# Performance work log

Hardware: AMD Instinct MI355X
Metric: run time of the kernel (lower is better)

The kernel has to match this reference:

```python
"""Hybrid YOCO-style decoder trunk: short gated-conv layers, then dilated sliding-window attention layers.

The first DEPTH//2 layers use the LFM2-style short gated convolution mixer. The residual stream after the
last of these layers (including its channel mixer) is RMS-normalised once and projected to a single K/V,
which every later dilated-attention layer reads; those layers project only their own queries.
Dilated attention (LongNet mixture of dilations, causal): each head evaluates three (window, dilation)
branches (128,1), (512,4), (2048,16). Each branch attends to keys at distances 0, d, 2d, ... <= window,
gathered by stride. The branches are merged with weights equal to their softmax denominators. A T5
relative-position bias (32 log buckets per head, one table shared by all attention layers) is added to
every logit, using the true token distance.
Every layer ends with a gated MLP that has a causal depthwise width-3 convolution between the
up-projection and the SiLU gate. Pre-RMSNorm before each sub-layer, plain residual adds, final RMSNorm.

Input  x: (BATCH, SEQ, D_MODEL) float32
Output  : (BATCH, SEQ, D_MODEL)
"""
import math
import jax, jax.numpy as jnp
from jax import lax

D_MODEL = 1024
BATCH = 16
SEQ = 4096
DEPTH = 2

N_HEADS = 16
HEAD_DIM = D_MODEL // N_HEADS
D_FF = ((8 * D_MODEL // 3) + 255) // 256 * 256
CONV_WIDTH = 3
DILATED_BRANCHES = ((128, 1), (512, 4), (2048, 16))
BLOCK = 128
REL_BUCKETS = 32
REL_MAX_DISTANCE = 2048
N_A_LAYERS = DEPTH // 2
N_B_LAYERS = DEPTH - N_A_LAYERS
RMS_EPS = 1e-6


def rmsnorm(x, g):
    xf = x.astype(jnp.float32)
    y = xf * lax.rsqrt(jnp.mean(xf * xf, axis=-1, keepdims=True) + RMS_EPS)
    return (y * g.astype(jnp.float32)).astype(x.dtype)


def causal_dwconv(x, w, b=None):
    """Causal depthwise conv over positions. x: (B, S, C), w: (CONV_WIDTH, C), tap k reads x[t-(W-1)+k]."""
    S = x.shape[1]
    xp = jnp.pad(x, ((0, 0), (CONV_WIDTH - 1, 0), (0, 0)))
    y = xp[:, 0:S] * w[0]
    for tap in range(1, CONV_WIDTH):
        y = y + xp[:, tap:tap + S] * w[tap]
    if b is not None:
        y = y + b
    return y


def t5_bucket(dist):
    """Unidirectional T5 relative-position bucket for non-negative distances (query - key)."""
    max_exact = REL_BUCKETS // 2
    n = jnp.maximum(dist, 0)
    nf = jnp.maximum(n, max_exact).astype(jnp.float32)
    large = max_exact + (jnp.log(nf / max_exact) / math.log(REL_MAX_DISTANCE / max_exact)
                         * (REL_BUCKETS - max_exact)).astype(jnp.int32)
    large = jnp.minimum(large, REL_BUCKETS - 1)
    return jnp.where(n < max_exact, n, large)


def short_conv_mixer(xn, w_in, conv_w, w_out):
    """y = W_out( B * conv3( C * h ) ), with [B | C | h] = one combined projection of xn."""
    b_gate, c_gate, h = jnp.split(xn @ w_in, 3, axis=-1)
    return (b_gate * causal_dwconv(c_gate * h, conv_w)) @ w_out


def conv_ffn(xn, w_up, conv_w, conv_b, w_down):
    """Gated MLP with a causal depthwise conv between the up-projection and the activation."""
    u = causal_dwconv(xn @ w_up, conv_w, conv_b)
    g, up = jnp.split(u, 2, axis=-1)
    return (jax.nn.silu(g) * up) @ w_down


def dilated_branch(q, k, v, rel_bias, window, dilation):
    """One causal (window, dilation) branch.

    q, k, v: (B, S, H, Dh). Position t attends to t - j*dilation for j = 0..window//dilation.
    Keys are gathered by stride: positions are split into `dilation` residue classes, and each class
    runs a banded causal attention of width window//dilation.
    Returns the unnormalised numerator (B,S,H,Dh), the denominator (B,S,H) and the row max (B,S,H).
    """
    B, S, H, Dh = q.shape
    P = BLOCK
    W = window // dilation
    L = S // dilation
    Lp = -(-L // P) * P
    nb = Lp // P

    def to_sub(t):
        return t.reshape(B, L, dilation, H, Dh).transpose(2, 0, 1, 3, 4)

    def to_blocks(t):
        return (t.reshape(dilation, B, nb, P, H, Dh).transpose(0, 2, 1, 3, 4, 5)
                .reshape(dilation * nb, B, P, H, Dh))

    qs = jnp.pad(to_sub(q), ((0, 0), (0, 0), (0, Lp - L), (0, 0), (0, 0)))
    ks = jnp.pad(to_sub(k), ((0, 0), (0, 0), (P, Lp - L), (0, 0), (0, 0)))
    vs = jnp.pad(to_sub(v), ((0, 0), (0, 0), (P, Lp - L), (0, 0), (0, 0)))
    q_blk = to_blocks(qs)
    k_prev, k_cur = to_blocks(ks[:, :, :Lp]), to_blocks(ks[:, :, P:])
    v_prev, v_cur = to_blocks(vs[:, :, :Lp]), to_blocks(vs[:, :, P:])
    blk_idx = jnp.tile(jnp.arange(nb, dtype=jnp.int32), dilation)

    qi = jnp.arange(P, dtype=jnp.int32)[:, None]
    kc = jnp.arange(2 * P, dtype=jnp.int32)[None, :]
    delta = qi + P - kc
    band = (delta >= 0) & (delta <= W)
    bias = rel_bias[t5_bucket(delta * dilation)].astype(jnp.float32).transpose(2, 0, 1)
    scale = HEAD_DIM ** -0.5

    def block_fn(args):
        qb, kp, kcur, vp, vcur, j = args
        kw = jnp.concatenate([kp, kcur], axis=1).astype(jnp.float32)
        vw = jnp.concatenate([vp, vcur], axis=1).astype(jnp.float32)
        s = jnp.einsum('bqhd,bkhd->bhqk', qb.astype(jnp.float32), kw) * scale + bias
        valid = band & ((j * P + kc - P) >= 0)
        s = jnp.where(valid, s, -jnp.inf)
        m = jnp.max(s, axis=-1)
        p = jnp.exp(s - m[..., None])
        den = jnp.sum(p, axis=-1)
        num = jnp.einsum('bhqk,bkhd->bqhd', p, vw)
        return num, den.transpose(0, 2, 1), m.transpose(0, 2, 1)

    num, den, mx = lax.map(block_fn, (q_blk, k_prev, k_cur, v_prev, v_cur, blk_idx))

    def from_blocks(t):
        t = t.reshape((dilation, nb, B, P) + t.shape[3:])
        t = jnp.moveaxis(jnp.moveaxis(t, 0, 3), 0, 1)
        t = t.reshape((B, Lp, dilation) + t.shape[4:])[:, :L]
        return t.reshape((B, S) + t.shape[3:])

    return from_blocks(num), from_blocks(den), from_blocks(mx)


def dilated_attention(xn, w_q, w_o, k, v, rel_bias):
    """Mixture-of-dilations attention against the shared K/V, merged by softmax denominators."""
    B, S, _ = xn.shape
    q = (xn @ w_q).reshape(B, S, N_HEADS, HEAD_DIM)
    branches = [dilated_branch(q, k, v, rel_bias, w, d) for (w, d) in DILATED_BRANCHES]
    m_all = jnp.max(jnp.stack([br[2] for br in branches]), axis=0)
    num_tot = jnp.zeros(q.shape, jnp.float32)
    den_tot = jnp.zeros(m_all.shape, jnp.float32)
    for num, den, mx in branches:
        wgt = jnp.exp(mx - m_all)
        num_tot = num_tot + wgt[..., None] * num
        den_tot = den_tot + wgt * den
    out = (num_tot / den_tot[..., None]).astype(xn.dtype).reshape(B, S, D_MODEL)
    return out @ w_o


def setup_inputs(seed: int = 0) -> dict:
    key = jax.random.key(seed)
    ks = jax.random.split(key, 17)
    f32 = jnp.float32
    D, F = D_MODEL, D_FF

    def nrm(k, shape, scale):
        return jax.random.normal(k, shape, f32) * scale

    def gain(k, shape):
        return 1.0 + 0.02 * jax.random.normal(k, shape, f32)

    return {
        "x": nrm(ks[0], (BATCH, SEQ, D), 1.0),
        "a_norm": gain(ks[1], (N_A_LAYERS, D)),
        "a_w_in": nrm(ks[2], (N_A_LAYERS, D, 3 * D), D ** -0.5),
        "a_conv": nrm(ks[3], (N_A_LAYERS, CONV_WIDTH, D), CONV_WIDTH ** -0.5),
        "a_w_out": nrm(ks[4], (N_A_LAYERS, D, D), D ** -0.5),
        "kv_norm": gain(ks[5], (D,)),
        "w_kv": nrm(ks[6], (D, 2 * D), D ** -0.5),
        "b_norm": gain(ks[7], (N_B_LAYERS, D)),
        "b_w_q": nrm(ks[8], (N_B_LAYERS, D, D), D ** -0.5),
        "b_w_o": nrm(ks[9], (N_B_LAYERS, D, D), D ** -0.5),
        "rel_bias": nrm(ks[10], (REL_BUCKETS, N_HEADS), 0.5),
        "ffn_norm": gain(ks[11], (DEPTH, D)),
        "ffn_w_up": nrm(ks[12], (DEPTH, D, 2 * F), D ** -0.5),
        "ffn_conv": nrm(ks[13], (DEPTH, CONV_WIDTH, 2 * F), CONV_WIDTH ** -0.5),
        "ffn_conv_b": nrm(ks[14], (DEPTH, 2 * F), 0.02),
        "ffn_w_down": nrm(ks[15], (DEPTH, F, D), F ** -0.5),
        "final_norm": gain(ks[16], (D,)),
    }


def reference(x, a_norm, a_w_in, a_conv, a_w_out, kv_norm, w_kv, b_norm, b_w_q, b_w_o, rel_bias,
              ffn_norm, ffn_w_up, ffn_conv, ffn_conv_b, ffn_w_down, final_norm):
    B, S, _ = x.shape
    h = x
    k = v = None
    for l in range(DEPTH):
        if l < N_A_LAYERS:
            h = h + short_conv_mixer(rmsnorm(h, a_norm[l]), a_w_in[l], a_conv[l], a_w_out[l])
        else:
            j = l - N_A_LAYERS
            h = h + dilated_attention(rmsnorm(h, b_norm[j]), b_w_q[j], b_w_o[j], k, v, rel_bias)
        h = h + conv_ffn(rmsnorm(h, ffn_norm[l]), ffn_w_up[l], ffn_conv[l], ffn_conv_b[l], ffn_w_down[l])
        if l == N_A_LAYERS - 1:
            k_flat, v_flat = jnp.split(rmsnorm(h, kv_norm) @ w_kv, 2, axis=-1)
            k = k_flat.reshape(B, S, N_HEADS, HEAD_DIM)
            v = v_flat.reshape(B, S, N_HEADS, HEAD_DIM)
    return rmsnorm(h, final_norm)
```

## Files before the change

### kernel.hip

```cpp
#include <hip/hip_runtime.h>
#include <hip/hip_cooperative_groups.h>
#include <cstdio>
#include <cstdint>
namespace cg = cooperative_groups;

constexpr int DM = 1024, NB = 16, SEQ = 4096, MT = NB * SEQ  , NH = 16, HD = 64, FF = 2816, FF2 = 2 * FF;
constexpr float RMS_EPS = 1e-6f;
constexpr float LOG2E = 1.4426950408889634f;

namespace pg8 {
#define PG8_LAS __attribute__((address_space(3)))
typedef unsigned short bf16_t;
typedef short bf16x8 __attribute__((ext_vector_type(8)));
typedef float f32x4 __attribute__((ext_vector_type(4)));
typedef unsigned u32x4 __attribute__((ext_vector_type(4)));
constexpr int BM = 256, BK = 64, HALF = 128, HTB = HALF * BK * 2  , STAGE_BYTES = 8 * HTB, NXCD = 8, WGM = 8;

__host__ __device__ __forceinline__ int lds_byte(int r, int c) { const int st = (r >> 4) * 2 + (c >> 5), rr = r & 15, cc = c & 31, ob = rr * 64 + cc * 2; return st * 1024 + (ob ^ (((ob >> 9) & 1) << 5)); }
__host__ __device__ __forceinline__ void stage_rc(int b, int& R, int& C) { const int st = b / 1024, sb = b % 1024, swz = sb ^ (((sb >> 9) & 1) << 5); R = (st >> 1) * 16 + swz / 64; C = (st & 1) * 32 + (swz % 64) / 2; }
__host__ __device__ __forceinline__ int perm32(int rho) { const int n = rho >> 4, i = rho & 15; return 8 * (i >> 2) + 4 * n + (i & 3); }

struct Unit { int pm, pn; };
struct Gemm { const bf16_t* A; const bf16_t* Bt; int M, N, K; };

// ... 397 lines not shown
#pragma unroll
    for (int j = 0; j < 6; ++j) { const int c = tid + 512 * j; int l = lb + (c >> 3); l = l < 0 ? 0 : l; const unsigned off = ((unsigned)l << lsh) + (unsigned)(c & 7) * 8u;
        P.k[j] = *(const u32x4*)(Kp + off); P.v[j] = *(const u32x4*)(Vp + off); }
}

template <bool FINAL>
__device__ __forceinline__ void attn_phase(lds_u8* lds, const Bufs& B) {
    int tid_ = threadIdx.x; asm volatile("" : "+v"(tid_));
    const int tid = tid_, lane = tid & 63, q = lane & 31, hi = lane >> 5; const int wid = __builtin_amdgcn_readfirstlane(tid >> 6);
    const int G = gridDim.x;
    const int nmine = unit_count<FINAL>(G); int ui = 0; if (nmine <= 0) return;
    ATT_LAS float* tb = (ATT_LAS float*)(lds + LDS_TB); ATT_LAS float* BT = (ATT_LAS float*)(lds + LDS_BT);
    Unit u = decode<FINAL>(0, G); Pre P; prefetch(P, u, B, tid, wid, q, hi);
    bf16x8 qn[4];
    if (!FINAL) { const size_t qt0 = (size_t)(u.b * NH + u.h) * SEQ + (size_t)(u.l0 + 32 * wid + q) * u.dil + u.res;
#pragma unroll
      for (int ks = 0; ks < 4; ++ks) qn[ks] = *(const bf16x8*)(B.Q + qt0 * HD + ks * 16 + hi * 8); }
    int tkey = -1;
    const int kbase = LDS_K + (32 * wid + q) * KROWB + hi * 16;
    const int g = lane >> 4, i16 = lane & 15;
    const int vbase = LDS_V + (32 * wid + 4 * (g >> 1) + (i16 >> 2)) * 64 + (16 * (g & 1) + 4 * (i16 & 3)) * 2;
    for (;;) {
        if (u.h * 32 + u.dil != tkey) { tkey = u.h * 32 + u.dil;
            if (tid < 129) tb[tid] = B.rel_bias[t5_bucket(tid * u.dil) * NH + u.h] * LOG2E;
            __syncthreads();
#pragma unroll
            for (int i = 0; i < 10; ++i) { const int idx = tid + 512 * i, j = idx & 3, ln = (idx >> 2) & 63, gq = (idx >> 8) & 3, kb = idx >> 10;
                const int delta = 128 - 32 * kb + (ln & 31) - (j + 8 * gq + 4 * (ln >> 5));
                BT[idx] = (delta >= 0 && delta <= 128) ? tb[delta < 0 ? 0 : (delta > 128 ? 128 : delta)] : NEG_BIG; }
#pragma unroll
            for (int i = 0; i < 2; ++i) BT[5 * 1024 + tid + 512 * i] = NEG_BIG; }
        const Unit cu = u; const int qpos = (cu.l0 + 32 * wid + q) * cu.dil + cu.res;
        const size_t qhm = (size_t)(cu.b * NH + cu.h) * SEQ + qpos;
        const size_t qtok = (size_t)cu.b * SEQ + qpos; const int hoff = cu.h * HD;
        bf16x8 qf[4];
#pragma unroll
        for (int ks = 0; ks < 4; ++ks) qf[ks] = FINAL ? *(const bf16x8*)(B.Q + qhm * HD + ks * 16 + hi * 8) : qn[ks];
#pragma unroll
        for (int j = 0; j < 6; ++j) { const int c = tid + 512 * j, row = c >> 3, ch = c & 7;
            *(ATT_LAS u32x4*)(lds + LDS_K + row * KROWB + ch * 16) = P.k[j];
            *(ATT_LAS u32x4*)(lds + LDS_V + (ch >> 2) * VBLK + row * 64 + (ch & 3) * 16) = P.v[j]; }
        __syncthreads();
        const bool has_next = ui + 1 < nmine;
        if (has_next) { u = decode<FINAL>(ui + 1, G); prefetch(P, u, B, tid, wid, q, hi); }
        const int kb0 = (cu.l0 == 0) ? (4 - wid > 0 ? 4 - wid : 0) : 0;
        f32x16 s[5];
#pragma unroll
        for (int kb = 0; kb < 5; ++kb) {
            if (!FINAL) {
                const int tsel = __builtin_amdgcn_readfirstlane(kb >= kb0 ? kb : 5);
#pragma unroll
                for (int gq = 0; gq < 4; ++gq) { const f32x4 t = *(const ATT_LAS f32x4*)(BT + ((tsel * 4 + gq) * 64 + lane) * 4);
                    s[kb][4 * gq] = t[0]; s[kb][4 * gq + 1] = t[1]; s[kb][4 * gq + 2] = t[2]; s[kb][4 * gq + 3] = t[3]; }
#pragma unroll
                for (int ks = 0; ks < 4; ++ks) { const bf16x8 kf = *(const ATT_LAS bf16x8*)(lds + kbase + kb * 32 * KROWB + ks * 32);
                    s[kb] = __builtin_amdgcn_mfma_f32_32x32x16_bf16(kf, qf[ks], s[kb], 0, 0, 0); }
            } else if (kb >= kb0) {
#pragma unroll
                for (int gq = 0; gq < 4; ++gq) { const f32x4 t = *(const ATT_LAS f32x4*)(BT + ((kb * 4 + gq) * 64 + lane) * 4); s[kb][4 * gq] = t[0]; s[kb][4 * gq + 1] = t[1]; s[kb][4 * gq + 2] = t[2]; s[kb][4 * gq + 3] = t[3]; }
#pragma unroll
                for (int ks = 0; ks < 4; ++ks) { const bf16x8 kf = *(const ATT_LAS bf16x8*)(lds + kbase + kb * 32 * KROWB + ks * 32);
                    s[kb] = __builtin_amdgcn_mfma_f32_32x32x16_bf16(kf, qf[ks], s[kb], 0, 0, 0); }
            } else {
#pragma unroll
                for (int r = 0; r < 16; ++r) s[kb][r] = NEG_BIG;
            }
        }
        float mx = NEG_BIG;
#pragma unroll
        for (int kb = 0; kb < 5; ++kb)
#pragma unroll
            for (int r = 0; r < 16; ++r) mx = fmaxf(mx, s[kb][r]);
        mx = fmaxf(mx, __shfl_xor(mx, 32));
        float lsum = 0.f; f32x16 o0 = {}, o1 = {};
        f32x2 st1 = {0.f, 0.f}, st2 = {0.f, 0.f}; u32x2 xa[4][2], xb[4][2];
#pragma unroll
        for (int kb = 0; kb < 5; ++kb) {
            if (!FINAL || kb >= kb0) {
#pragma unroll
                for (int r = 0; r < 16; ++r) { s[kb][r] = __builtin_amdgcn_exp2f(s[kb][r] - mx); lsum += s[kb][r]; }
                u32x4 pw0, pw1;
                pw0.x = cvtpk(s[kb][0], s[kb][1]); pw0.y = cvtpk(s[kb][2], s[kb][3]); pw0.z = cvtpk(s[kb][4], s[kb][5]); pw0.w = cvtpk(s[kb][6], s[kb][7]);
                pw1.x = cvtpk(s[kb][8], s[kb][9]); pw1.y = cvtpk(s[kb][10], s[kb][11]); pw1.z = cvtpk(s[kb][12], s[kb][13]); pw1.w = cvtpk(s[kb][14], s[kb][15]);
                const bf16x8 p0 = __builtin_bit_cast(bf16x8, pw0), p1 = __builtin_bit_cast(bf16x8, pw1);
#pragma unroll
                for (int db = 0; db < 2; ++db) {
                    const int a = vbase + db * VBLK + kb * 32 * 64;
                    const v4i16 a0 = __builtin_amdgcn_ds_read_tr16_b64_v4i16((ATT_LAS v4i16*)(lds + a));
                    const v4i16 a1 = __builtin_amdgcn_ds_read_tr16_b64_v4i16((ATT_LAS v4i16*)(lds + a + 8 * 64));
                    const v4i16 a2 = __builtin_amdgcn_ds_read_tr16_b64_v4i16((ATT_LAS v4i16*)(lds + a + 16 * 64));
                    const v4i16 a3 = __builtin_amdgcn_ds_read_tr16_b64_v4i16((ATT_LAS v4i16*)(lds + a + 24 * 64));
                    const bf16x8 v0 = (bf16x8){a0[0], a0[1], a0[2], a0[3], a1[0], a1[1], a1[2], a1[3]};
                    const bf16x8 v1 = (bf16x8){a2[0], a2[1], a2[2], a2[3], a3[0], a3[1], a3[2], a3[3]};
                    if (db == 0) { o0 = __builtin_amdgcn_mfma_f32_32x32x16_bf16(v0, p0, o0, 0, 0, 0); o0 = __builtin_amdgcn_mfma_f32_32x32x16_bf16(v1, p1, o0, 0, 0, 0); }
                    else         { o1 = __builtin_amdgcn_mfma_f32_32x32x16_bf16(v0, p0, o1, 0, 0, 0); o1 = __builtin_amdgcn_mfma_f32_32x32x16_bf16(v1, p1, o1, 0, 0, 0); }
                }
            }
            if (kb == 2) __builtin_amdgcn_sched_barrier(0);
            if (FINAL && kb == 2) {
            st1 = *(const f32x2*)(B.STa + qhm * 2); st2 = *(const f32x2*)(B.STb + qhm * 2);
            const size_t ooff = qhm * HD + 4 * hi;
#pragma unroll
            for (int gq = 0; gq < 4; ++gq)
#pragma unroll
                for (int db = 0; db < 2; ++db) { xa[gq][db] = *(const u32x2*)(B.Oa + ooff + 32 * db + 8 * gq); xb[gq][db] = *(const u32x2*)(B.Ob + ooff + 32 * db + 8 * gq); }
            }
            if (!FINAL && kb == 2 && has_next) { const size_t qt1 = (size_t)(u.b * NH + u.h) * SEQ + (size_t)(u.l0 + 32 * wid + q) * u.dil + u.res;
#pragma unroll
                for (int ks = 0; ks < 4; ++ks) qn[ks] = *(const bf16x8*)(B.Q + qt1 * HD + ks * 16 + hi * 8); }
        }
        const float l_tot = lsum + __shfl_xor(lsum, 32);
        if (!FINAL) {
            const float inv = 1.0f / l_tot;
            bf16_t* op = (cu.dil == 1 ? B.Oa : B.Ob) + qhm * HD + 4 * hi;
#pragma unroll
            for (int gq = 0; gq < 4; ++gq) {
                u32x2 w0, w1; w0.x = cvtpk(o0[4 * gq] * inv, o0[4 * gq + 1] * inv); w0.y = cvtpk(o0[4 * gq + 2] * inv, o0[4 * gq + 3] * inv);
                w1.x = cvtpk(o1[4 * gq] * inv, o1[4 * gq + 1] * inv); w1.y = cvtpk(o1[4 * gq + 2] * inv, o1[4 * gq + 3] * inv);
                *(u32x2*)(op + 8 * gq) = w0; *(u32x2*)(op + 32 + 8 * gq) = w1; }
            if (hi == 0) *(f32x2*)((cu.dil == 1 ? B.STa : B.STb) + qhm * 2) = (f32x2){mx, l_tot};
        } else {
            const f32x2 s1 = st1, s2 = st2;
            const float m_all = fmaxf(fmaxf(s1.x, s2.x), mx);
            const float e1 = s1.y * __builtin_amdgcn_exp2f(s1.x - m_all), e2 = s2.y * __builtin_amdgcn_exp2f(s2.x - m_all), e3 = __builtin_amdgcn_exp2f(mx - m_all);
            const float inv = 1.0f / (e1 + e2 + e3 * l_tot);
            const float c1 = e1 * inv, c2 = e2 * inv, c3 = e3 * inv;
            const size_t ooff = qtok * DM + hoff + 4 * hi;
#pragma unroll
            for (int gq = 0; gq < 4; ++gq) {
#pragma unroll
                for (int db = 0; db < 2; ++db) {
                    const u32x2 x1 = xa[gq][db], x2 = xb[gq][db];
                    const float a0 = db == 0 ? o0[4 * gq] : o1[4 * gq], a1 = db == 0 ? o0[4 * gq + 1] : o1[4 * gq + 1], a2 = db == 0 ? o0[4 * gq + 2] : o1[4 * gq + 2], a3 = db == 0 ? o0[4 * gq + 3] : o1[4 * gq + 3];
                    u32x2 w; w.x = cvtpk(c1 * bf_lo(x1.x) + c2 * bf_lo(x2.x) + c3 * a0, c1 * bf_hi(x1.x) + c2 * bf_hi(x2.x) + c3 * a1);
                    w.y = cvtpk(c1 * bf_lo(x1.y) + c2 * bf_lo(x2.y) + c3 * a2, c1 * bf_hi(x1.y) + c2 * bf_hi(x2.y) + c3 * a3);
                    *(u32x2*)(B.Oout + ooff + 32 * db + 8 * gq) = w; } }
        }
        __syncthreads();
        if (!has_next) break;
        ++ui;
    }
}
}

#define LAS __attribute__((address_space(3)))
typedef unsigned short bf16;
typedef unsigned v4u __attribute__((ext_vector_type(4)));
typedef unsigned v2u __attribute__((ext_vector_type(2)));
typedef float f32x4 __attribute__((ext_vector_type(4)));
constexpr int NWAVES = 8, NTHREADS = 512;
constexpr size_t MiB = 1u << 20;
constexpr size_t WS_SS = 0;
constexpr size_t WS_E = 4 * MiB;
constexpr size_t WS_ST = 28 * MiB;
constexpr size_t WS_WIN = 48 * MiB, WS_WOUT = 54 * MiB, WS_WUP0 = 56 * MiB, WS_WUP1 = 67 * MiB, WS_WD0 = 78 * MiB, WS_WD1 = 84 * MiB, WS_WQKV = 90 * MiB, WS_WO = 96 * MiB;
constexpr size_t WS_XN = 128 * MiB;
constexpr size_t WS_BIG = 256 * MiB;
constexpr size_t WS_O = 640 * MiB;
constexpr size_t WS_O2 = 768 * MiB;
constexpr size_t WS_OF = 896 * MiB;
constexpr size_t WS_END = 1024 * MiB;
constexpr int LDS_RING = 131072, LDS_X = LDS_RING, LDS_BYTES = LDS_RING + 24576;

__device__ __forceinline__ unsigned f2bf(float f) { unsigned u = __builtin_bit_cast(unsigned, f); return (u + 0x7fffu + ((u >> 16) & 1u)) >> 16; }
__device__ __forceinline__ unsigned pk2(float lo, float hi) { return f2bf(lo) | (f2bf(hi) << 16); }
__device__ __forceinline__ float bflo(unsigned w) { return __builtin_bit_cast(float, w << 16); }
__device__ __forceinline__ float bfhi(unsigned w) { return __builtin_bit_cast(float, w & 0xffff0000u); }
__device__ __forceinline__ float wave_sum(float v) {
#pragma unroll
    for (int o = 1; o < 64; o <<= 1) v += __shfl_xor(v, o);
    return v;
}
__device__ __forceinline__ void transpose_item(const float* W, int K, int N, const float* gain, bf16* WT, int k0, int n0, int drow0, LAS float* scr, int lane) {
    float wv[32];
#pragma unroll
    for (int i = 0; i < 32; ++i) wv[i] = W[(size_t)(k0 + 2 * i + (lane >> 5)) * N + n0 + (lane & 31)];
#pragma unroll
    for (int i = 0; i < 32; ++i) { const int kk = 2 * i + (lane >> 5); const float gk = gain ? gain[k0 + kk] : 1.0f; scr[kk * 33 + (lane & 31)] = wv[i] * gk; }
    asm volatile("s_waitcnt lgkmcnt(0)" ::: "memory");
    const int c = lane & 7;
#pragma unroll
    for (int j = 0; j < 4; ++j) { const int n = (lane >> 3) + 8 * j; const LAS float* s = scr + (8 * c) * 33 + n;
        v4u o; o.x = pk2(s[0 * 33], s[1 * 33]); o.y = pk2(s[2 * 33], s[3 * 33]); o.z = pk2(s[4 * 33], s[5 * 33]); o.w = pk2(s[6 * 33], s[7 * 33]);
        *(v4u*)(WT + (size_t)(drow0 + n) * K + k0 + 8 * c) = o; }
    asm volatile("s_waitcnt lgkmcnt(0)" ::: "memory");
}
template <int MODE> __device__ __forceinline__ int dest_row(int n0) {
    if (MODE == 0) return n0;
    if (MODE == 1) { if (n0 < DM) return n0; const int part = (n0 - DM) / DM  , j = (n0 - DM) % DM; return DM + (j / 128) * 256 + part * 128 + (j % 128); }
    { const int part = n0 / FF, j = n0 % FF; return (j / 128) * 256 + part * 128 + (j % 128); }
}
template <int MODE> __device__ __forceinline__ void convert_matrix(const float* W, int K, int N, const float* gain, bf16* WT, int row_off, LAS float* scr, int gw, int ngw, int lane) {
    const int nblk = N / 32, items = (K / 64) * nblk;
    for (int it = gw; it < items; it += ngw) { const int kb = it / nblk, nb = it % nblk; transpose_item(W, K, N, gain, WT, 64 * kb, 32 * nb, row_off + dest_row<MODE>(32 * nb), scr, lane); }
}

struct Args {
    const float* x; const float* a_norm; const float* a_w_in; const float* a_conv; const float* a_w_out; const float* kv_norm; const float* w_kv; const float* b_norm; const float* b_w_q; const float* b_w_o;
    const float* rel_bias; const float* ffn_norm; const float* ffn_w_up; const float* ffn_conv; const float* ffn_conv_b; const float* ffn_w_down; const float* final_norm;
    float* out; unsigned char* ws;
};

template <class Epi> __device__ __forceinline__ void run_gemm(LAS unsigned char* lds, const bf16* A, const bf16* Bt, int N, int K, const Epi& E) {
    pg8::Gemm g{A, Bt, MT, N, K}; pg8::StaticOrder S; S.init(MT, N, (int)gridDim.x, (int)blockIdx.x);
    pg8::gemm_phase<Epi, pg8::StaticOrder, true, true>(lds, lds + LDS_X, g, S, E);
}

__device__ __forceinline__ void ffn_fixup(const float* E, const float* cw, const float* cb, bf16* ACT, int gtid, int gthreads) {
    const int per = FF / 4, total = 256 * per;
    for (int it = gtid; it < total; it += gthreads) { const int pm = it / per, a = (it % per) * 4;
        if ((pm & 15) == 0) continue;
        const int pn = a >> 7, j7 = a & 127, eg = 256 * pn + j7;
        const float* Ec = E + (size_t)pm * 4 * FF2; const float* Ep = E + (size_t)(pm - 1) * 4 * FF2;
        f32x4 uu[2][2];
#pragma unroll
        for (int part = 0; part < 2; ++part) { const int e = eg + part * 128, oc = part * FF + a;
            const f32x4 w0 = *(const f32x4*)(cw + oc), w1 = *(const f32x4*)(cw + FF2 + oc), w2 = *(const f32x4*)(cw + 2 * FF2 + oc), bb = *(const f32x4*)(cb + oc);
            const f32x4 r0 = *(const f32x4*)(Ec + e), r1 = *(const f32x4*)(Ec + FF2 + e), pm2 = *(const f32x4*)(Ep + 2 * FF2 + e), pm1 = *(const f32x4*)(Ep + 3 * FF2 + e);
            uu[part][0] = w2 * r0 + w1 * pm1 + w0 * pm2 + bb; uu[part][1] = w2 * r1 + w1 * r0 + w0 * pm1 + bb; }
#pragma unroll
        for (int j = 0; j < 2; ++j) { f32x4 o;
#pragma unroll
            for (int i = 0; i < 4; ++i) o[i] = pg8::silu_f(uu[0][j][i]) * uu[1][j][i];
            v2u w; w.x = pk2(o[0], o[1]); w.y = pk2(o[2], o[3]); *(v2u*)(ACT + (size_t)(pm * 256 + j) * FF + a) = w; }
    }
}

#ifndef DUP_MASK
#define DUP_MASK 0
#endif
#define PH(k) for (int rep_ = 0; rep_ < 1 + ((DUP_MASK >> (k)) & 1); ++rep_)
#define a (*ap_)
__global__ void __launch_bounds__(NTHREADS, 2) yoco_fwd(Args a_unused) {
    extern __shared__ __attribute__((aligned(16))) unsigned char lds_raw[];
    LAS unsigned char* lds = (LAS unsigned char*)lds_raw;
    cg::grid_group grid = cg::this_grid();
    typedef const __attribute__((address_space(4))) Args* ArgsP;
    const ArgsP ap0 = (ArgsP)__builtin_amdgcn_kernarg_segment_ptr();
#define PHASE_ARGS() ArgsP ap_ = ap0; asm volatile("" : "+s"(ap_)); unsigned char* ws = ap_->ws; \
    int tid_ = threadIdx.x; asm volatile("" : "+v"(tid_)); const int tid = tid_, lane = tid & 63, wave = __builtin_amdgcn_readfirstlane(tid >> 6); \
    const int G = gridDim.x, gw = blockIdx.x * NWAVES + wave, ngw = G * NWAVES, gtid = blockIdx.x * NTHREADS + tid, gthreads = G * NTHREADS; (void)lane; (void)gw; (void)ngw; (void)gtid; (void)gthreads; \
    float* SS1 = (float*)(ws + WS_SS); float* SS2 = SS1 + 4 * MT; float* SS3 = SS2 + 4 * MT; float* SS4 = SS3 + 4 * MT; \
    float* EB = (float*)(ws + WS_E); float* ST1 = (float*)(ws + WS_ST); float* ST2 = ST1 + (size_t)MT * NH * 2; \
    bf16 *Win_t = (bf16*)(ws + WS_WIN), *Wout_t = (bf16*)(ws + WS_WOUT), *Wup0_t = (bf16*)(ws + WS_WUP0), *Wup1_t = (bf16*)(ws + WS_WUP1), *Wd0_t = (bf16*)(ws + WS_WD0), *Wd1_t = (bf16*)(ws + WS_WD1), \
         *Wqkv_t = (bf16*)(ws + WS_WQKV), *Wo_t = (bf16*)(ws + WS_WO); \
    bf16* XN = (bf16*)(ws + WS_XN); bf16* Bg = (bf16*)(ws + WS_BIG); bf16* CH = Bg + (size_t)MT * DM; bf16* Y = CH + (size_t)MT * DM; bf16* ACT = Bg; \
    bf16 *Qb = Bg, *Kb = CH, *Vb = Y; bf16* Ob = (bf16*)(ws + WS_O); bf16* O1 = Ob; bf16* O2 = (bf16*)(ws + WS_O2); bf16* OF = (bf16*)(ws + WS_OF); (void)OF; \
    (void)SS1; (void)SS2; (void)SS3; (void)SS4; (void)EB; (void)ST1; (void)ST2; (void)Win_t; (void)Wout_t; (void)Wup0_t; (void)Wup1_t; (void)Wd0_t; (void)Wd1_t; (void)Wqkv_t; (void)Wo_t; \
    (void)XN; (void)Bg; (void)CH; (void)Y; (void)ACT; (void)Qb; (void)Kb; (void)Vb; (void)Ob; (void)O1; (void)O2;

    PH(0) { PHASE_ARGS()
        LAS float* scr = (LAS float*)(lds + wave * 16384);
        convert_matrix<1>(a.a_w_in, DM, 3 * DM, nullptr, Win_t, 0, scr, gw, ngw, lane);
        convert_matrix<0>(a.a_w_out, DM, DM, nullptr, Wout_t, 0, scr, gw, ngw, lane);
        convert_matrix<2>(a.ffn_w_up, DM, FF2, a.ffn_norm, Wup0_t, 0, scr, gw, ngw, lane);
        convert_matrix<2>(a.ffn_w_up + (size_t)DM * FF2, DM, FF2, a.ffn_norm + DM, Wup1_t, 0, scr, gw, ngw, lane);
        convert_matrix<0>(a.ffn_w_down, FF, DM, nullptr, Wd0_t, 0, scr, gw, ngw, lane);
        convert_matrix<0>(a.ffn_w_down + (size_t)FF * DM, FF, DM, nullptr, Wd1_t, 0, scr, gw, ngw, lane);
        convert_matrix<0>(a.b_w_q, DM, DM, a.b_norm, Wqkv_t, 0, scr, gw, ngw, lane);
        convert_matrix<0>(a.w_kv, DM, 2 * DM, a.kv_norm, Wqkv_t, DM, scr, gw, ngw, lane);
        convert_matrix<0>(a.b_w_o, DM, DM, nullptr, Wo_t, 0, scr, gw, ngw, lane);
        for (int m = gw; m < MT; m += 2 * ngw) {
            const int m1 = m + ngw;
            const bool two = m1 < MT;
            const f32x4* xr0 = (const f32x4*)(a.x + (size_t)m * DM) + lane; const f32x4* xr1 = (const f32x4*)(a.x + (size_t)(two ? m1 : m) * DM) + lane;
            f32x4 v0[4], v1[4]; float s0 = 0.f, s1 = 0.f;
#pragma unroll
            for (int j = 0; j < 4; ++j) { v0[j] = xr0[64 * j]; v1[j] = xr1[64 * j]; }
#pragma unroll
            for (int j = 0; j < 4; ++j) { s0 += (v0[j].x * v0[j].x + v0[j].y * v0[j].y) + (v0[j].z * v0[j].z + v0[j].w * v0[j].w); s1 += (v1[j].x * v1[j].x + v1[j].y * v1[j].y) + (v1[j].z * v1[j].z + v1[j].w * v1[j].w); }
            const float r0 = __builtin_amdgcn_rsqf(wave_sum(s0) * (1.0f / DM) + RMS_EPS), r1 = __builtin_amdgcn_rsqf(wave_sum(s1) * (1.0f / DM) + RMS_EPS);
            v2u* o0 = (v2u*)(XN + (size_t)m * DM) + lane; v2u* o1 = (v2u*)(XN + (size_t)m1 * DM) + lane;
#pragma unroll
            for (int j = 0; j < 4; ++j) { const f32x4 gn = ((const f32x4*)a.a_norm)[lane + 64 * j];
                v2u w; w.x = pk2(v0[j].x * r0 * gn.x, v0[j].y * r0 * gn.y); w.y = pk2(v0[j].z * r0 * gn.z, v0[j].w * r0 * gn.w); o0[64 * j] = w;
                if (two) { v2u w1; w1.x = pk2(v1[j].x * r1 * gn.x, v1[j].y * r1 * gn.y); w1.y = pk2(v1[j].z * r1 * gn.z, v1[j].w * r1 * gn.w); o1[64 * j] = w1; } }
        }
    }
    grid.sync();
    PH(1) { PHASE_ARGS() pg8::EpiWin E{Bg, CH}; run_gemm(lds, XN, Win_t, 3 * DM, DM, E); }
    grid.sync();
    PH(2) { PHASE_ARGS()
        const int total = (MT / 8) * (DM / 8);
        const float* cw = a.a_conv;
        for (int it = gtid; it < total; it += gthreads) { const int cg8 = (it % (DM / 8)) * 8, t0 = (it / (DM / 8)) * 8;
            float w0[8], w1[8], w2[8];
#pragma unroll
            for (int i = 0; i < 8; ++i) { w0[i] = cw[cg8 + i]; w1[i] = cw[DM + cg8 + i]; w2[i] = cw[2 * DM + cg8 + i]; }
            float p2[8], p1[8];
            if ((t0 & (SEQ - 1)) == 0) {
#pragma unroll
                for (int i = 0; i < 8; ++i) { p2[i] = 0.f; p1[i] = 0.f; }
            } else { const v4u a2 = *(const v4u*)(CH + (size_t)(t0 - 2) * DM + cg8), a1 = *(const v4u*)(CH + (size_t)(t0 - 1) * DM + cg8);
                p2[0] = bflo(a2.x); p2[1] = bfhi(a2.x); p2[2] = bflo(a2.y); p2[3] = bfhi(a2.y); p2[4] = bflo(a2.z); p2[5] = bfhi(a2.z); p2[6] = bflo(a2.w); p2[7] = bfhi(a2.w);
                p1[0] = bflo(a1.x); p1[1] = bfhi(a1.x); p1[2] = bflo(a1.y); p1[3] = bfhi(a1.y); p1[4] = bflo(a1.z); p1[5] = bfhi(a1.z); p1[6] = bflo(a1.w); p1[7] = bfhi(a1.w); }
            v4u c4a[8], b4a[8];
#pragma unroll
            for (int t = 0; t < 8; ++t) { const size_t off = (size_t)(t0 + t) * DM + cg8; c4a[t] = *(const v4u*)(CH + off); b4a[t] = *(const v4u*)(Bg + off); }
#pragma unroll
            for (int t = 0; t < 8; ++t) { const size_t off = (size_t)(t0 + t) * DM + cg8; const v4u c4 = c4a[t], b4 = b4a[t];
                float c[8], bgt[8], y[8];
                c[0] = bflo(c4.x); c[1] = bfhi(c4.x); c[2] = bflo(c4.y); c[3] = bfhi(c4.y); c[4] = bflo(c4.z); c[5] = bfhi(c4.z); c[6] = bflo(c4.w); c[7] = bfhi(c4.w);
                bgt[0] = bflo(b4.x); bgt[1] = bfhi(b4.x); bgt[2] = bflo(b4.y); bgt[3] = bfhi(b4.y); bgt[4] = bflo(b4.z); bgt[5] = bfhi(b4.z); bgt[6] = bflo(b4.w); bgt[7] = bfhi(b4.w);
#pragma unroll
                for (int i = 0; i < 8; ++i) { y[i] = bgt[i] * (w2[i] * c[i] + w1[i] * p1[i] + w0[i] * p2[i]); p2[i] = p1[i]; p1[i] = c[i]; }
                v4u o; o.x = pk2(y[0], y[1]); o.y = pk2(y[2], y[3]); o.z = pk2(y[4], y[5]); o.w = pk2(y[6], y[7]); *(v4u*)(Y + off) = o; }
        }
    }
    grid.sync();
    PH(3) { PHASE_ARGS() pg8::EpiRes<true> E{a.x, XN, SS1}; run_gemm(lds, Y, Wout_t, DM, DM, E); }
    grid.sync();
    PH(4) { PHASE_ARGS() pg8::EpiFfnUp E{ACT, EB, SS1, a.ffn_conv, a.ffn_conv_b}; run_gemm(lds, XN, Wup0_t, FF2, DM, E); }
    grid.sync();
    PH(5) { PHASE_ARGS() ffn_fixup(EB, a.ffn_conv, a.ffn_conv_b, ACT, gtid, gthreads); }
    grid.sync();
    PH(6) { PHASE_ARGS() pg8::EpiRes<false> E{nullptr, XN, SS2}; run_gemm(lds, ACT, Wd0_t, DM, FF, E); }
    grid.sync();
    PH(7) { PHASE_ARGS() pg8::EpiQKV E{Qb, SS2, 0.125f * LOG2E}; run_gemm(lds, XN, Wqkv_t, 3 * DM, DM, E); }
    grid.sync();
    PH(8) { PHASE_ARGS()
        att::Bufs B{Qb, Kb, Vb, a.rel_bias, O1, O2, ST1, ST2, OF};
        att::attn_phase<false>(lds, B);
    }
    grid.sync();
    PH(9) { PHASE_ARGS()
        att::Bufs B{Qb, Kb, Vb, a.rel_bias, O1, O2, ST1, ST2, OF};
        att::attn_phase<true>(lds, B);
    }
    grid.sync();
    PH(10) { PHASE_ARGS() pg8::EpiRes<false> E{nullptr, XN, SS3}; run_gemm(lds, OF, Wo_t, DM, DM, E); }
    grid.sync();
    PH(11) { PHASE_ARGS() pg8::EpiFfnUp E{ACT, EB, SS3, a.ffn_conv + 3 * FF2, a.ffn_conv_b + FF2}; run_gemm(lds, XN, Wup1_t, FF2, DM, E); }
    grid.sync();
    PH(12) { PHASE_ARGS() ffn_fixup(EB, a.ffn_conv + 3 * FF2, a.ffn_conv_b + FF2, ACT, gtid, gthreads); }
    grid.sync();
    PH(13) { PHASE_ARGS() pg8::EpiRes<false> E{nullptr, XN, SS4}; run_gemm(lds, ACT, Wd1_t, DM, FF, E); }
    grid.sync();
    PH(14) { PHASE_ARGS() for (int m0 = gw; m0 < MT; m0 += 4 * ngw) {
        v4u hb[4][2]; float rs[4];
#pragma unroll
        for (int r = 0; r < 4; ++r) { const int m = m0 + r * ngw < MT ? m0 + r * ngw : m0; const v4u* hr = (const v4u*)(XN + (size_t)m * DM) + lane; hb[r][0] = hr[0]; hb[r][1] = hr[64]; rs[r] = pg8::row_rstd(SS4, m); }
#pragma unroll
        for (int r = 0; r < 4; ++r) { const int m = m0 + r * ngw; if (m < MT) { f32x4* xr = (f32x4*)(a.out + (size_t)m * DM);
#pragma unroll
            for (int j = 0; j < 2; ++j) { const v4u h = hb[r][j]; const int c = (lane + 64 * j) * 8; const float s = rs[r];
                const f32x4 g0 = *(const f32x4*)(a.final_norm + c), g1 = *(const f32x4*)(a.final_norm + c + 4);
                xr[(c >> 2)] = (f32x4){bflo(h.x) * s * g0.x, bfhi(h.x) * s * g0.y, bflo(h.y) * s * g0.z, bfhi(h.y) * s * g0.w};
                xr[(c >> 2) + 1] = (f32x4){bflo(h.z) * s * g1.x, bfhi(h.z) * s * g1.y, bflo(h.w) * s * g1.z, bfhi(h.w) * s * g1.w}; } } }
    } }
}

#undef a
extern "C" void kernel_launch(void* const* d_in, const int* in_sizes, int n_in, void* d_out, int out_size, void* d_ws, size_t ws_size, hipStream_t stream) {
    static int grid = 0;
    if (grid == 0) {
        if (n_in != 17 || in_sizes[0] != MT * DM || out_size != MT * DM || ws_size < WS_END) { fprintf(stderr, "kernel_launch: unexpected shapes (n_in %d, in0 %d, out %d, ws %zu)\n", n_in, n_in > 0 ? in_sizes[0] : -1, out_size, ws_size); grid = -1; return; }
        int dev = 0, cus = 0, per_cu = 0;
        hipGetDevice(&dev); hipDeviceGetAttribute(&cus, hipDeviceAttributeMultiprocessorCount, dev);
        if (hipFuncSetAttribute((const void*)yoco_fwd, hipFuncAttributeMaxDynamicSharedMemorySize, LDS_BYTES) != hipSuccess) { fprintf(stderr, "kernel_launch: hipFuncSetAttribute failed\n"); grid = -1; return; }
        if (hipOccupancyMaxActiveBlocksPerMultiprocessor(&per_cu, (const void*)yoco_fwd, NTHREADS, LDS_BYTES) != hipSuccess || per_cu < 1) { fprintf(stderr, "kernel_launch: occupancy query says %d\n", per_cu); per_cu = 1; }
        (void)hipGetLastError();
        grid = cus * 1;
    }
    if (grid < 0) return;
    Args a{};
    a.x = (const float*)d_in[0]; a.a_norm = (const float*)d_in[1]; a.a_w_in = (const float*)d_in[2]; a.a_conv = (const float*)d_in[3]; a.a_w_out = (const float*)d_in[4];
    a.kv_norm = (const float*)d_in[5]; a.w_kv = (const float*)d_in[6]; a.b_norm = (const float*)d_in[7]; a.b_w_q = (const float*)d_in[8]; a.b_w_o = (const float*)d_in[9];
    a.rel_bias = (const float*)d_in[10]; a.ffn_norm = (const float*)d_in[11]; a.ffn_w_up = (const float*)d_in[12]; a.ffn_conv = (const float*)d_in[13]; a.ffn_conv_b = (const float*)d_in[14];
    a.ffn_w_down = (const float*)d_in[15]; a.final_norm = (const float*)d_in[16];
    a.out = (float*)d_out; a.ws = (unsigned char*)d_ws;
    void* args[] = {&a};
    hipError_t e = hipLaunchCooperativeKernel((const void*)yoco_fwd, dim3(grid), dim3(NTHREADS), args, LDS_BYTES, stream);
    if (e != hipSuccess) fprintf(stderr, "cooperative launch failed: %s (grid %d)\n", hipGetErrorString(e), grid);
}
```

Measured before the change: 4.363 ms.

## Replace cooperative grid.sync with hierarchical per-XCD atomic barrier

Adds a custom two-level grid barrier. Workgroups first count arrivals on a per-XCD counter, and the last arrival on each XCD then synchronises with the other XCDs through a top-level counter and generation word. This replaces most grid.sync calls between phases, aiming to cut cross-die atomic traffic and barrier latency. The barrier words need a memset on every launch, and the spin loops include a timeout escape that could hide a deadlock.

```diff
diff --git a/kernel.hip b/kernel.hip
--- a/kernel.hip
+++ b/kernel.hip
@@ -573,6 +573,7 @@
 constexpr size_t MiB = 1u << 20;
 constexpr size_t WS_SS = 0;
 constexpr size_t WS_E = 4 * MiB;
+constexpr size_t WS_BAR = 46 * MiB, WS_BAR_BYTES = 16384;
 constexpr size_t WS_ST = 28 * MiB;
 constexpr size_t WS_WIN = 48 * MiB, WS_WOUT = 54 * MiB, WS_WUP0 = 56 * MiB, WS_WUP1 = 67 * MiB, WS_WD0 = 78 * MiB, WS_WD1 = 84 * MiB, WS_WQKV = 90 * MiB, WS_WO = 96 * MiB;
 constexpr size_t WS_XN = 128 * MiB;
@@ -581,7 +582,7 @@
 constexpr size_t WS_O2 = 768 * MiB;
 constexpr size_t WS_OF = 896 * MiB;
 constexpr size_t WS_END = 1024 * MiB;
-constexpr int LDS_RING = 131072, LDS_X = LDS_RING, LDS_BYTES = LDS_RING + 24576;
+constexpr int LDS_RING = 131072, LDS_X = LDS_RING, LDS_MISC = LDS_RING + 24576  , LDS_BYTES = LDS_MISC + 64;
 
 __device__ __forceinline__ unsigned f2bf(float f) { unsigned u = __builtin_bit_cast(unsigned, f); return (u + 0x7fffu + ((u >> 16) & 1u)) >> 16; }
 __device__ __forceinline__ unsigned pk2(float lo, float hi) { return f2bf(lo) | (f2bf(hi) << 16); }
@@ -614,6 +615,75 @@
 template <int MODE> __device__ __forceinline__ void convert_matrix(const float* W, int K, int N, const float* gain, bf16* WT, int row_off, LAS float* scr, int gw, int ngw, int lane) {
     const int nblk = N / 32, items = (K / 64) * nblk;
     for (int it = gw; it < items; it += ngw) { const int kb = it / nblk, nb = it % nblk; transpose_item(W, K, N, gain, WT, 64 * kb, 32 * nb, row_off + dest_row<MODE>(32 * nb), scr, lane); }
+}
+
+typedef unsigned v4u_unused_;
+#define XB_TMO      128
+#define XB_XCNT(j)  (256  + 64 * (j))
+#define XB_XSUB(j)  (1280 + 64 * (j))
+#define XB_XGEN(j)  (2304 + 64 * (j))
+#define XB_TOP      3328
+#define XB_TOPGEN   3392
+#define XCD_BAR_WORDS 3456
+#define XB_SPIN_CAP (1u << 18)
+
+__device__ __forceinline__ unsigned xb_ld(unsigned* p)              { return __hip_atomic_load(p, __ATOMIC_RELAXED, __HIP_MEMORY_SCOPE_AGENT); }
+__device__ __forceinline__ unsigned xb_add(unsigned* p, unsigned v) { return __hip_atomic_fetch_add(p, v, __ATOMIC_RELAXED, __HIP_MEMORY_SCOPE_AGENT); }
+__device__ __forceinline__ unsigned xb_xcc_id() { return (unsigned)__builtin_amdgcn_s_getreg((3 << 11) | 20) & 0xFu; }
+#define XB_SPIN(cond, bar) do { unsigned _sp = 0; while (cond) { __builtin_amdgcn_s_sleep(1); \
+    if ((++_sp & 255u) == 0u) { if (xb_ld(&(bar)[XB_TMO])) break; if (_sp > XB_SPIN_CAP) { atomicAdd(&(bar)[XB_TMO], 1u); break; } } } } while (0)
+
+struct XcdBarrier {
+    unsigned* bar; unsigned x;
+    volatile LAS unsigned* st;
+};
+
+__device__ __forceinline__ XcdBarrier xcd_barrier_post(unsigned* bar, volatile LAS unsigned* st) {
+    XcdBarrier b; b.bar = bar; b.x = xb_xcc_id(); b.st = st;
+    if (threadIdx.x == 0) (void)xb_add(&bar[XB_XCNT(b.x)], 1u);
+    return b;
+}
+__device__ __forceinline__ void xcd_barrier_complete(unsigned* bar, unsigned x, unsigned& nloc, unsigned& nx) {
+    const unsigned G = gridDim.x * gridDim.y * gridDim.z;
+    unsigned sum, cnt, mine, sp = 0u;
+    for (;;) {
+        sum = 0u; cnt = 0u; mine = 0u;
+#pragma unroll
+        for (unsigned j = 0; j < 16; ++j) { const unsigned c = xb_ld(&bar[XB_XCNT(j)]); sum += c; cnt += (c > 0u) ? 1u : 0u; mine = (j == x) ? c : mine; }
+        if (sum == G) break;
+        __builtin_amdgcn_s_sleep(1);
+        if ((++sp & 255u) == 0u) { if (xb_ld(&bar[XB_TMO])) break; if (sp > XB_SPIN_CAP) { atomicAdd(&bar[XB_TMO], 1u); break; } }
+    }
+    nloc = mine > 0u ? mine : 1u; nx = cnt > 0u ? cnt : 1u;
+}
+
+__device__ __forceinline__ void xcd_barrier(const XcdBarrier& b) {
+    asm volatile("s_waitcnt vmcnt(0)" ::: "memory");
+    __syncthreads();
+    if (threadIdx.x == 0) {
+        unsigned* bar = b.bar;
+        __builtin_amdgcn_s_waitcnt(0);
+        unsigned nloc = b.st[0], nx = b.st[1];
+        if (nloc == 0u) { xcd_barrier_complete(bar, b.x, nloc, nx); b.st[0] = nloc; b.st[1] = nx; }
+        const unsigned old = xb_add(&bar[XB_XSUB(b.x)], 1u);
+        const unsigned gen = old / nloc;
+        if (old + 1u == (gen + 1u) * nloc) {
+            __builtin_amdgcn_fence(__ATOMIC_RELEASE, "agent");
+            asm volatile("s_waitcnt vmcnt(0)" ::: "memory");
+            const unsigned og = xb_add(&bar[XB_TOP], 1u);
+            const unsigned tg = og / nx;
+            if (og + 1u == (tg + 1u) * nx) xb_add(&bar[XB_TOPGEN], 1u);
+            else XB_SPIN(xb_ld(&bar[XB_TOPGEN]) == tg, bar);
+            __builtin_amdgcn_fence(__ATOMIC_ACQUIRE, "agent");
+            xb_add(&bar[XB_XGEN(b.x)], 1u);
+            asm volatile("s_waitcnt vmcnt(0)" ::: "memory");
+        } else {
+            XB_SPIN(xb_ld(&bar[XB_XGEN(b.x)]) == gen, bar);
+            __builtin_amdgcn_fence(__ATOMIC_ACQUIRE, "agent");
+            asm volatile("s_waitcnt vmcnt(0)" ::: "memory");
+        }
+    }
+    __syncthreads();
 }
 
 struct Args {
@@ -656,8 +726,13 @@
     extern __shared__ __attribute__((aligned(16))) unsigned char lds_raw[];
     LAS unsigned char* lds = (LAS unsigned char*)lds_raw;
     cg::grid_group grid = cg::this_grid();
+    volatile LAS unsigned* MISC = (volatile LAS unsigned*)(lds + LDS_MISC);
+    if (threadIdx.x < 2) MISC[threadIdx.x] = 0u;
+    __syncthreads();
     typedef const __attribute__((address_space(4))) Args* ArgsP;
     const ArgsP ap0 = (ArgsP)__builtin_amdgcn_kernarg_segment_ptr();
+    (void)xcd_barrier_post((unsigned*)(ap0->ws + WS_BAR), MISC);
+#define GRID_BAR() do { XcdBarrier b_; b_.bar = (unsigned*)(ap0->ws + WS_BAR); b_.x = xb_xcc_id(); b_.st = MISC; xcd_barrier(b_); } while (0)
 #define PHASE_ARGS() ArgsP ap_ = ap0; asm volatile("" : "+s"(ap_)); unsigned char* ws = ap_->ws; \
     int tid_ = threadIdx.x; asm volatile("" : "+v"(tid_)); const int tid = tid_, lane = tid & 63, wave = __builtin_amdgcn_readfirstlane(tid >> 6); \
     const int G = gridDim.x, gw = blockIdx.x * NWAVES + wave, ngw = G * NWAVES, gtid = blockIdx.x * NTHREADS + tid, gthreads = G * NTHREADS; (void)lane; (void)gw; (void)ngw; (void)gtid; (void)gthreads; \
@@ -700,7 +775,7 @@
     }
     grid.sync();
     PH(1) { PHASE_ARGS() pg8::EpiWin E{Bg, CH}; run_gemm(lds, XN, Win_t, 3 * DM, DM, E); }
-    grid.sync();
+    GRID_BAR();
     PH(2) { PHASE_ARGS()
         const int total = (MT / 8) * (DM / 8);
         const float* cw = a.a_conv;
@@ -728,35 +803,35 @@
                 v4u o; o.x = pk2(y[0], y[1]); o.y = pk2(y[2], y[3]); o.z = pk2(y[4], y[5]); o.w = pk2(y[6], y[7]); *(v4u*)(Y + off) = o; }
         }
     }
-    grid.sync();
+    GRID_BAR();
     PH(3) { PHASE_ARGS() pg8::EpiRes<true> E{a.x, XN, SS1}; run_gemm(lds, Y, Wout_t, DM, DM, E); }
-    grid.sync();
+    GRID_BAR();
     PH(4) { PHASE_ARGS() pg8::EpiFfnUp E{ACT, EB, SS1, a.ffn_conv, a.ffn_conv_b}; run_gemm(lds, XN, Wup0_t, FF2, DM, E); }
-    grid.sync();
+    GRID_BAR();
     PH(5) { PHASE_ARGS() ffn_fixup(EB, a.ffn_conv, a.ffn_conv_b, ACT, gtid, gthreads); }
-    grid.sync();
+    GRID_BAR();
     PH(6) { PHASE_ARGS() pg8::EpiRes<false> E{nullptr, XN, SS2}; run_gemm(lds, ACT, Wd0_t, DM, FF, E); }
-    grid.sync();
+    GRID_BAR();
     PH(7) { PHASE_ARGS() pg8::EpiQKV E{Qb, SS2, 0.125f * LOG2E}; run_gemm(lds, XN, Wqkv_t, 3 * DM, DM, E); }
-    grid.sync();
+    GRID_BAR();
     PH(8) { PHASE_ARGS()
         att::Bufs B{Qb, Kb, Vb, a.rel_bias, O1, O2, ST1, ST2, OF};
         att::attn_phase<false>(lds, B);
     }
-    grid.sync();
+    GRID_BAR();
     PH(9) { PHASE_ARGS()
         att::Bufs B{Qb, Kb, Vb, a.rel_bias, O1, O2, ST1, ST2, OF};
         att::attn_phase<true>(lds, B);
     }
-    grid.sync();
+    GRID_BAR();
     PH(10) { PHASE_ARGS() pg8::EpiRes<false> E{nullptr, XN, SS3}; run_gemm(lds, OF, Wo_t, DM, DM, E); }
-    grid.sync();
+    GRID_BAR();
     PH(11) { PHASE_ARGS() pg8::EpiFfnUp E{ACT, EB, SS3, a.ffn_conv + 3 * FF2, a.ffn_conv_b + FF2}; run_gemm(lds, XN, Wup1_t, FF2, DM, E); }
-    grid.sync();
+    GRID_BAR();
     PH(12) { PHASE_ARGS() ffn_fixup(EB, a.ffn_conv + 3 * FF2, a.ffn_conv_b + FF2, ACT, gtid, gthreads); }
-    grid.sync();
+    GRID_BAR();
     PH(13) { PHASE_ARGS() pg8::EpiRes<false> E{nullptr, XN, SS4}; run_gemm(lds, ACT, Wd1_t, DM, FF, E); }
-    grid.sync();
+    GRID_BAR();
     PH(14) { PHASE_ARGS() for (int m0 = gw; m0 < MT; m0 += 4 * ngw) {
         v4u hb[4][2]; float rs[4];
 #pragma unroll
@@ -790,6 +865,7 @@
     a.rel_bias = (const float*)d_in[10]; a.ffn_norm = (const float*)d_in[11]; a.ffn_w_up = (const float*)d_in[12]; a.ffn_conv = (const float*)d_in[13]; a.ffn_conv_b = (const float*)d_in[14];
     a.ffn_w_down = (const float*)d_in[15]; a.final_norm = (const float*)d_in[16];
     a.out = (float*)d_out; a.ws = (unsigned char*)d_ws;
+    if (hipMemsetAsync((char*)d_ws + WS_BAR, 0, WS_BAR_BYTES, stream) != hipSuccess) { fprintf(stderr, "kernel_launch: memset of the barrier words failed\n"); return; }
     void* args[] = {&a};
     hipError_t e = hipLaunchCooperativeKernel((const void*)yoco_fwd, dim3(grid), dim3(NTHREADS), args, LDS_BYTES, stream);
     if (e != hipSuccess) fprintf(stderr, "cooperative launch failed: %s (grid %d)\n", hipGetErrorString(e), grid);
```

Measured after the change: 4.142 ms. 1.05x faster.
